# Performance work log

Hardware: AMD Instinct MI355X
Metric: run time of the kernel (lower is better)

Reference implementation:

```python
import math
import jax
import jax.numpy as jnp
from jax import lax

D_MODEL = 1024
BATCH = 4
SEQ = 4096
DEPTH = 4
DEC_BATCH = 2
DEC_SEQ = 16384

N_EVEN = (DEPTH + 1) // 2
N_ODD = DEPTH // 2
MIX_WIDTH = D_MODEL
S5_WIDTH = D_MODEL // 2
S5_GROUP = 16
S5_GROUPS = S5_WIDTH // S5_GROUP
S5_STATE = 64
RW_WIDTH = D_MODEL // 2
RW_HEAD = 64
RW_HEADS = RW_WIDTH // RW_HEAD
RW_LORA = 32
RW_DECAY_SCALE = math.exp(-0.5)
RW_GN_EPS = 64e-5
EVEN_IN = 2 * S5_WIDTH + 4 * RW_WIDTH + 2 * RW_LORA
EVEN_SPLITS = (S5_WIDTH, 2 * S5_WIDTH, 2 * S5_WIDTH + RW_WIDTH, 2 * S5_WIDTH + 2 * RW_WIDTH, 2 * S5_WIDTH + 3 * RW_WIDTH, 2 * S5_WIDTH + 4 * RW_WIDTH, 2 * S5_WIDTH + 4 * RW_WIDTH + RW_LORA)
HY_WIDTH = D_MODEL
HY_ORDER = 2
HY_BANDS = 16
HY_EMB = 1 + 2 * HY_BANDS
HY_HIDDEN = 64
HY_FAST_DECAY = 0.3
HY_SLOW_DECAY = 1.5
HY_DECAY_TARGET = 1e-2
LN_EPS = 1e-5
DN_ALPHA = (2 * DEPTH) ** 0.25
DN_BETA = (8 * DEPTH) ** -0.25


def layer_norm(x, g, b):
    xf = x.astype(jnp.float32)
    mean = jnp.mean(xf, -1, keepdims=True)
    var = jnp.mean(jnp.square(xf - mean), -1, keepdims=True)
    y = (xf - mean) * lax.rsqrt(var + LN_EPS) * g.astype(jnp.float32) + b.astype(jnp.float32)
    return y.astype(x.dtype)


def token_shift(x, mu):
    xp = jnp.pad(x, ((0, 0), (1, 1), (0, 0)))
    return x + mu * (0.5 * (xp[:, :-2] + xp[:, 2:]) - x)


def short_conv3(x, w, b):
    xp = jnp.pad(x, ((0, 0), (1, 1), (0, 0)))
    return xp[:, :-2] * w[0] + xp[:, 1:-1] * w[1] + xp[:, 2:] * w[2] + b


def diagonal_linear_scan(lam_bar, drive):
    decay = jnp.broadcast_to(lam_bar, (drive.shape[0], 1) + lam_bar.shape)

    def combine(left, right):
        a_l, b_l = left
        a_r, b_r = right
        return a_l * a_r, a_r * b_l + b_r

    _, states = lax.associative_scan(combine, (decay, drive), axis=0)
    return states


def s5_branch(u, p, i):
    f32 = jnp.float32
    bsz, L, _ = u.shape
    uf = u.astype(f32)
    b_mat = lax.complex(p["s5_b_re"][i].astype(f32), p["s5_b_im"][i].astype(f32))
    ug = uf.reshape(bsz, L, S5_GROUPS, S5_GROUP).astype(jnp.complex64)
    bu = jnp.einsum("blgp,gnp->lbgn", ug, b_mat)
    y = uf * p["s5_d"][i].astype(f32)
    for d in range(2):
        lam = lax.complex(p["s5_lambda_re"][i][d].astype(f32), p["s5_lambda_im"][i][d].astype(f32))
        dt = jnp.exp(p["s5_log_step"][i][d].astype(f32))[:, None]
        lam_bar = jnp.exp(lam * dt)
        drive = bu * ((lam_bar - 1.0) / lam)
        if d == 1:
            drive = jnp.flip(drive, 0)
        states = diagonal_linear_scan(lam_bar, drive)
        if d == 1:
            states = jnp.flip(states, 0)
        c_mat = lax.complex(p["s5_c_re"][i][d].astype(f32), p["s5_c_im"][i][d].astype(f32))
        y = y + jnp.einsum("lbgn,gpn->blgp", states, c_mat).real.reshape(bsz, L, S5_WIDTH)
    y = jax.nn.gelu(y)
    return y * jax.nn.sigmoid(y @ p["s5_glu_w"][i].astype(f32) + p["s5_glu_b"][i].astype(f32))


def rwkv7_scan(r, w, k, v, kk, b):
    bsz, L, H, N = r.shape

    def step(S, inp):
        r_t, w_t, k_t, v_t, kk_t, b_t = inp
        sa = jnp.einsum("bhvk,bhk->bhv", S, -kk_t)
        S = S * w_t[:, :, None, :] + sa[..., None] * b_t[:, :, None, :] + v_t[..., None] * k_t[:, :, None, :]
        y = jnp.einsum("bhvk,bhk->bhv", S, r_t)
        return S, y

    S0 = jnp.zeros((bsz, H, N, N), jnp.float32)
    xs = (jnp.moveaxis(r, 1, 0), jnp.moveaxis(w, 1, 0), jnp.moveaxis(k, 1, 0),
          jnp.moveaxis(v, 1, 0), jnp.moveaxis(kk, 1, 0), jnp.moveaxis(b, 1, 0))
    _, ys = lax.scan(step, S0, xs)
    return jnp.moveaxis(ys, 0, 1)


def rwkv7_branch(r, k, v, wd, ad, p, i):
    f32 = jnp.float32
    bsz, L, _ = r.shape
    hs = (bsz, L, RW_HEADS, RW_HEAD)
    mu = p["rw_mu_rkv"][i].astype(f32)
    mu_l = p["rw_mu_lora"][i].astype(f32)
    r = token_shift(r.astype(f32), mu[0])
    k = token_shift(k.astype(f32), mu[1])
    v = token_shift(v.astype(f32), mu[2])
    wt = jnp.tanh(token_shift(wd.astype(f32), mu_l[0]))
    at = token_shift(ad.astype(f32), mu_l[1])
    kk = (k * p["rw_k_k"][i].astype(f32)).reshape(hs)
    kk = kk / jnp.maximum(jnp.sqrt(jnp.sum(kk * kk, -1, keepdims=True)), 1e-12)
    rh = r.reshape(hs)
    vh = v.reshape(hs)
    k_a = p["rw_k_a"][i].astype(f32)
    outs = []
    for d in range(2):
        decay = jnp.exp(-RW_DECAY_SCALE * jax.nn.sigmoid(p["rw_w0"][i][d].astype(f32) + wt @ p["rw_w_up"][i][d].astype(f32)))
        a = jax.nn.sigmoid(p["rw_a0"][i][d].astype(f32) + at @ p["rw_a_up"][i].astype(f32))
        k_d = (k * (1.0 + (a - 1.0) * k_a)).reshape(hs)
        b_d = kk * a.reshape(hs)
        seq = (rh, decay.reshape(hs), k_d, vh, kk, b_d)
        if d == 1:
            seq = tuple(jnp.flip(t, 1) for t in seq)
        y_d = rwkv7_scan(*seq)
        outs.append(jnp.flip(y_d, 1) if d == 1 else y_d)
    y = outs[0] + outs[1]
    mean = jnp.mean(y, -1, keepdims=True)
    var = jnp.mean(jnp.square(y - mean), -1, keepdims=True)
    y = ((y - mean) * lax.rsqrt(var + RW_GN_EPS)).reshape(bsz, L, RW_WIDTH)
    y = y * p["rw_lnx_w"][i].astype(f32) + p["rw_lnx_b"][i].astype(f32)
    bonus = jnp.sum(rh * k.reshape(hs) * p["rw_r_k"][i].astype(f32), -1, keepdims=True) * vh
    return y + bonus.reshape(bsz, L, RW_WIDTH)


def even_mixer(x, p, i):
    f32 = jnp.float32
    proj = x @ p["ev_w_in"][i]
    u_a, z_a, r, k, v, z_b, wd, ad = jnp.split(proj, EVEN_SPLITS, axis=-1)
    y_a = s5_branch(u_a, p, i) * jax.nn.silu(z_a.astype(f32))
    y_b = rwkv7_branch(r, k, v, wd, ad, p, i) * jax.nn.silu(z_b.astype(f32))
    y = jnp.concatenate([y_a, y_b], axis=-1).astype(x.dtype)
    return y @ p["ev_w_out"][i]


def hyena_filters(L, p, i):
    f32 = jnp.float32
    t = jnp.linspace(0.0, 1.0, L, dtype=f32)[:, None]
    w = 2.0 * math.pi * jnp.arange(L, dtype=f32)[:, None] / L
    f = jnp.linspace(1e-4, HY_BANDS - 1, HY_BANDS, dtype=f32)[None, :]
    z = jnp.concatenate([t, jnp.cos(f * w), -jnp.sin(f * w)], axis=-1)
    freq = p["hy_f_freq"][i].astype(f32)
    h = jnp.sin(freq * (z @ p["hy_f_w1"][i].astype(f32) + p["hy_f_b1"][i].astype(f32)))
    h = jnp.sin(freq * (h @ p["hy_f_w2"][i].astype(f32) + p["hy_f_b2"][i].astype(f32)))
    h = (h @ p["hy_f_w3"][i].astype(f32)).reshape(L, 2, HY_ORDER, HY_WIDTH)
    deltas = jnp.abs(jnp.linspace(math.log(HY_DECAY_TARGET) / HY_SLOW_DECAY, math.log(HY_DECAY_TARGET) / HY_FAST_DECAY, HY_WIDTH, dtype=f32))
    h = h * jnp.exp(-t * deltas)[:, None, None, :]
    h = h * lax.rsqrt(jnp.sum(h * h, axis=(0, 1), keepdims=True))
    g = jnp.concatenate([h[:, 0], jnp.zeros((1, HY_ORDER, HY_WIDTH), f32), jnp.flip(h[1:, 1], 0)], axis=0)
    return jnp.fft.rfft(g, axis=0)


def hyena_mixer(x, p, i):
    f32 = jnp.float32
    bsz, L, _ = x.shape
    proj = x @ p["hy_w_in"][i]
    streams = short_conv3(proj[..., :3 * HY_WIDTH].astype(f32), p["hy_short_w"][i].astype(f32), p["hy_short_b"][i].astype(f32))
    v, x1, x2 = jnp.split(streams, 3, axis=-1)
    gate = proj[..., 3 * HY_WIDTH:].astype(f32)
    g_hat = hyena_filters(L, p, i)
    f_bias = p["hy_f_bias"][i].astype(f32)
    z = v
    for o, x_o in enumerate((x1, x2)):
        zc = jnp.fft.irfft(jnp.fft.rfft(z, n=2 * L, axis=1) * g_hat[:, o], n=2 * L, axis=1)[:, :L]
        z = x_o * (zc + z * f_bias[o])
    y = (z * jax.nn.silu(gate)).astype(x.dtype)
    return y @ p["hy_w_out"][i]


def encoder_trunk(x, p):
    for layer in range(DEPTH):
        i = layer // 2
        if layer % 2 == 0:
            f = even_mixer(x, p, i)
        else:
            f = hyena_mixer(x, p, i)
        x = layer_norm(DN_ALPHA * x + f, p["ln_g"][layer], p["ln_b"][layer])
    return x


def setup_inputs(seed: int = 0) -> dict:
    key = jax.random.key(seed)
    ks = iter(jax.random.split(key, 40))
    f32 = jnp.float32

    def nrm(shape, scale):
        return scale * jax.random.normal(next(ks), shape, f32)

    def unif(shape, lo, hi):
        return jax.random.uniform(next(ks), shape, f32, minval=lo, maxval=hi)

    NE, NO, G, N, P = N_EVEN, N_ODD, S5_GROUPS, S5_STATE, S5_GROUP
    return {
        "x_prompt": nrm((BATCH, SEQ, D_MODEL), 1.0),
        "x_sample": nrm((DEC_BATCH, DEC_SEQ, D_MODEL), 1.0),
        "ev_w_in": nrm((NE, D_MODEL, EVEN_IN), D_MODEL ** -0.5),
        "ev_w_out": nrm((NE, MIX_WIDTH, D_MODEL), DN_BETA * MIX_WIDTH ** -0.5),
        "s5_lambda_re": -0.5 * (1.0 + nrm((NE, 2, G, N), 0.02)),
        "s5_lambda_im": math.pi * jnp.arange(N, dtype=f32) + nrm((NE, 2, G, N), 0.01),
        "s5_log_step": unif((NE, 2, G), math.log(1e-3), math.log(1e-1)),
        "s5_b_re": nrm((NE, G, N, P), (2 * P) ** -0.5),
        "s5_b_im": nrm((NE, G, N, P), (2 * P) ** -0.5),
        "s5_c_re": nrm((NE, 2, G, P, N), (2 * N) ** -0.5),
        "s5_c_im": nrm((NE, 2, G, P, N), (2 * N) ** -0.5),
        "s5_d": nrm((NE, S5_WIDTH), 1.0),
        "s5_glu_w": nrm((NE, S5_WIDTH, S5_WIDTH), S5_WIDTH ** -0.5),
        "s5_glu_b": nrm((NE, S5_WIDTH), 0.01),
        "rw_mu_rkv": unif((NE, 3, RW_WIDTH), 0.0, 1.0),
        "rw_mu_lora": unif((NE, 2, RW_LORA), 0.0, 1.0),
        "rw_w0": jnp.linspace(-4.0, 2.0, RW_WIDTH, dtype=f32) + nrm((NE, 2, RW_WIDTH), 0.1),
        "rw_w_up": nrm((NE, 2, RW_LORA, RW_WIDTH), 0.1 * RW_LORA ** -0.5),
        "rw_a0": nrm((NE, 2, RW_WIDTH), 0.1),
        "rw_a_up": nrm((NE, RW_LORA, RW_WIDTH), 0.1 * RW_LORA ** -0.5),
        "rw_k_k": 0.85 + nrm((NE, RW_WIDTH), 0.02),
        "rw_k_a": 1.0 + nrm((NE, RW_WIDTH), 0.02),
# ... rest of the reference not shown
```

## Files before the change

kernel.hip:

```cpp
#include <hip/hip_runtime.h>
#include <hip/hip_cooperative_groups.h>
#include <cstdio>
#include <cstdint>
namespace cg = cooperative_groups;

#ifndef ONE_LAUNCH
#define ONE_LAUNCH 1
#endif

#define DEVI __device__ __forceinline__
constexpr int NT = 512;
constexpr int T = 49152;
constexpr int TPROMPT = 16384;
constexpr int LDS_BYTES = 133120;
constexpr int NPH_EVEN = 11, NPH_ODD = 6;
constexpr int NPHASES = 2 * (NPH_EVEN + NPH_ODD);

typedef __attribute__((ext_vector_type(8))) short bf16x8;
typedef __attribute__((ext_vector_type(4))) float f32x4;
typedef unsigned short ushort_t;
typedef float f32x2 __attribute__((ext_vector_type(2)));

struct Params { const float* in[38]; float* out; unsigned char* ws; int ph_lo; int ph_hi; };

// ... 876 lines not shown
#pragma unroll 8
      for (int j = 0; j < 64; ++j) {
        const float sv = Ss[v * 64 + j];
        const float4 pr = *(const float4*)(Ps + j * 64 + ks);
        acc.x += sv * pr.x; acc.y += sv * pr.y; acc.z += sv * pr.z; acc.w += sv * pr.w;
      }
      cur = acc;
    }
    __syncthreads();
  }
}

struct PostIn { float r[6], k[6], v[6], g[4], y[4]; };
DEVI void post_load(const ushort_t* __restrict__ PRW, const float* __restrict__ YR, int item, int lane, PostIn& o) {
  const int tok0 = (item >> 3) * 4, h = item & 7, cc = h * 64 + lane;
  int s0, L; seq_of(tok0, s0, L);
#pragma unroll
  for (int j = 0; j < 6; ++j) {
    const int tok = tok0 - 1 + j;
    o.r[j] = 0.f; o.k[j] = 0.f; o.v[j] = 0.f;
    if (tok >= s0 && tok < s0 + L) {
      const ushort_t* row = PRW + (size_t)tok * 2112;
      o.r[j] = bf2f(row[cc]); o.k[j] = bf2f(row[512 + cc]); o.v[j] = bf2f(row[1024 + cc]);
    }
  }
#pragma unroll
  for (int e = 0; e < 4; ++e) { o.g[e] = bf2f(PRW[(size_t)(tok0 + e) * 2112 + 1536 + cc]); o.y[e] = YR[(size_t)(tok0 + e) * 512 + cc]; }
}
__device__ void rwkv_post(const Params& p, int i) {
  const ushort_t* __restrict__ PRW = (const ushort_t*)(p.ws + OFF_PRW);
  const float* __restrict__ YR = (const float*)(p.ws + OFF_YS);
  ushort_t* __restrict__ Y = (ushort_t*)(p.ws + OFF_Y);
  const int lane = tidx() & 63, gw = bidx() * 8 + (tidx() >> 6), nw = gridDim.x * 8;
  PostIn cur, nxt;
  if (gw < (T / 4) * 8) post_load(PRW, YR, gw, lane, cur);
  for (int item = gw; item < (T / 4) * 8; item += nw) {
    const int tok0 = (item >> 3) * 4, h = item & 7, cc = h * 64 + lane;
    if (item + nw < (T / 4) * 8) post_load(PRW, YR, item + nw, lane, nxt);
    const float mur = p.in[I_MURKV][(i * 3 + 0) * 512 + cc], muk = p.in[I_MURKV][(i * 3 + 1) * 512 + cc], muv = p.in[I_MURKV][(i * 3 + 2) * 512 + cc];
    const float lw = p.in[I_LNXW][i * 512 + cc], lb = p.in[I_LNXB][i * 512 + cc], rk = p.in[I_RK][i * 512 + cc];
#pragma unroll
    for (int e = 0; e < 4; ++e) {
      const float rr = cur.r[e + 1] + mur * (0.5f * (cur.r[e] + cur.r[e + 2]) - cur.r[e + 1]);
      const float kx = cur.k[e + 1] + muk * (0.5f * (cur.k[e] + cur.k[e + 2]) - cur.k[e + 1]);
      const float vv = cur.v[e + 1] + muv * (0.5f * (cur.v[e] + cur.v[e + 2]) - cur.v[e + 1]);
      const float mean = wsum_fast(cur.y[e]) * (1.f / 64.f);
      const float dlt = cur.y[e] - mean;
      const float var = wsum_fast(dlt * dlt) * (1.f / 64.f);
      const float yn = dlt * __builtin_amdgcn_rsqf(var + 64e-5f) * lw + lb;
      const float bonus = wsum_fast(rr * kx * rk) * vv;
      Y[(size_t)(tok0 + e) * 1024 + 512 + cc] = f2bf((yn + bonus) * (cur.g[e] * fast_sigmoid(cur.g[e])));
    }
    cur = nxt;
  }
}

__device__ void hy_filter_mlp(const Params& p, int i) {
  float* H2 = (float*)(p.ws + OFF_H2);
  const int lane = tidx() & 63, gw = bidx() * 8 + (tidx() >> 6), nw = gridDim.x * 8;
  const float fr = p.in[I_FFREQ][i * 64 + lane], b1 = p.in[I_FB1][i * 64 + lane], b2 = p.in[I_FB2][i * 64 + lane];
  for (int row = gw; row < 20480; row += nw) {
    const int L = row < 4096 ? 4096 : 16384, t = row < 4096 ? row : row - 4096;
    const float w = 6.283185307179586f * (float)t / (float)L;
    float z = 0.f;
    if (lane == 0) z = (float)t / (float)(L - 1);
    else if (lane <= 32) {
      const int bi = (lane - 1) & 15;
      const float f = 1e-4f + (float)bi * ((15.f - 1e-4f) / 15.f);
      z = lane <= 16 ? cosf(f * w) : -sinf(f * w);
    }
    float a = b1;
#pragma unroll 3
    for (int k = 0; k < 33; ++k) a += __shfl(z, k) * p.in[I_FW1][((size_t)i * 33 + k) * 64 + lane];
    const float h1 = sinf(fr * a);
    float c = b2;
#pragma unroll 8
    for (int k = 0; k < 64; ++k) c += __shfl(h1, k) * p.in[I_FW2][((size_t)i * 64 + k) * 64 + lane];
    H2[(row < 4096 ? (size_t)0 : (size_t)4096 * 64) + (size_t)lane * L + t] = sinf(fr * c);
  }
}

DEVI constexpr int swz(int i) { return i ^ ((i & 32) ? 21 : 0) ^ ((i & 64) ? 26 : 0); }
DEVI int swzF(int t) { return (swz(t >> 1) << 1) | (t & 1); }
DEVI f32x2 cmul_pk(f32x2 a, float c, float sn) { return a * f32x2{c, c} + f32x2{-a.y, a.x} * f32x2{sn, sn}; }
template <int LOGN, int NSEQ>
__device__ void fft_dif(float2* buf_) {
  constexpr int N = 1 << LOGN;
  f32x2* buf = (f32x2*)buf_;
  const int tid = tidx();
#pragma unroll
  for (int ps = 0; ps < LOGN / 2; ++ps) {
    const int lh = LOGN - 1 - 2 * ps;
    const int h = 1 << lh, hh = h >> 1;
    const float inv2h = 1.f / (float)(2 * h);
#pragma unroll 4
    for (int qg = tid; qg < NSEQ * N / 4; qg += NT) {
      const int q = qg & (N / 4 - 1), sb = (qg >> (LOGN - 2)) << LOGN;
      const int pos = q & (hh - 1), grp = q >> (lh - 1);
      const int e0 = sb + swz((grp << (lh + 1)) + pos);
      const int o1 = swz(hh), o2 = swz(h), o3 = swz(h + hh);
      const f32x2 x0 = buf[e0], x1 = buf[e0 ^ o1], x2 = buf[e0 ^ o2], x3 = buf[e0 ^ o3];
      const float f1 = (float)pos * inv2h;
      const float c1 = __builtin_amdgcn_cosf(f1), s1 = -__builtin_amdgcn_sinf(f1);
      const float c2 = c1 * c1 - s1 * s1, s2 = 2.f * c1 * s1;
      const f32x2 a0 = x0 + x2, a1 = x1 + x3;
      const f32x2 a2 = cmul_pk(x0 - x2, c1, s1);
      const f32x2 t3 = cmul_pk(x1 - x3, c1, s1);
      const f32x2 a3 = f32x2{t3.y, -t3.x};
      buf[e0] = a0 + a1;
      buf[e0 ^ o1] = cmul_pk(a0 - a1, c2, s2);
      buf[e0 ^ o2] = a2 + a3;
      buf[e0 ^ o3] = cmul_pk(a2 - a3, c2, s2);
    }
    __syncthreads();
  }
}
template <int LOGN, int NSEQ>
__device__ void fft_dit_inv(float2* buf_) {
  constexpr int N = 1 << LOGN;
  f32x2* buf = (f32x2*)buf_;
  const int tid = tidx();
#pragma unroll
  for (int ps = 0; ps < LOGN / 2; ++ps) {
    const int lh = 2 * ps;
    const int h = 1 << lh;
    const float inv4h = 1.f / (float)(4 * h);
#pragma unroll 4
    for (int qg = tid; qg < NSEQ * N / 4; qg += NT) {
      const int q = qg & (N / 4 - 1), sb = (qg >> (LOGN - 2)) << LOGN;
      const int pos = q & (h - 1), grp = q >> lh;
      const int e0 = sb + swz((grp << (lh + 2)) + pos);
      const int o1 = swz(h), o2 = swz(2 * h), o3 = swz(3 * h);
      const f32x2 x0 = buf[e0], x1 = buf[e0 ^ o1], x2 = buf[e0 ^ o2], x3 = buf[e0 ^ o3];
      const float f2 = (float)pos * inv4h;
      const float c2 = __builtin_amdgcn_cosf(f2), s2 = __builtin_amdgcn_sinf(f2);
      const float c1 = c2 * c2 - s2 * s2, s1 = 2.f * c2 * s2;
      const f32x2 b1 = cmul_pk(x1, c1, s1), b3 = cmul_pk(x3, c1, s1);
      const f32x2 a0 = x0 + b1, a1 = x0 - b1, a2 = x2 + b3, a3 = x2 - b3;
      const f32x2 cc2 = cmul_pk(a2, c2, s2);
      const f32x2 t3 = cmul_pk(a3, c2, s2);
      const f32x2 cc3 = f32x2{-t3.y, t3.x};
      buf[e0] = a0 + cc2;
      buf[e0 ^ o2] = a0 - cc2;
      buf[e0 ^ o1] = a1 + cc3;
      buf[e0 ^ o3] = a1 - cc3;
    }
    __syncthreads();
  }
}
template <int LOGN, int NSEQ>
__device__ void spectrum_extract(const float2* buf, float4* __restrict__ GPa, float4* __restrict__ GPb, float scale_a, float scale_b) {
  constexpr int Lc = 1 << LOGN;
#pragma unroll 2
  for (int jg = tidx(); jg < NSEQ * Lc / 2; jg += NT) {
    const int j = jg & (Lc / 2 - 1), sq = jg >> (LOGN - 1), sb = sq << LOGN;
    float4* GP = sq ? GPb : GPa;
    const float scale = sq ? scale_b : scale_a;
    if (j == 0) {
      const float2 c = buf[sb], ch = buf[sb + 1];
      GP[0] = float4{(c.x + c.y) * scale, (c.x - c.y) * scale, ch.x * scale, -ch.y * scale};
    } else {
      const int pos = 2 * j;
      const int k = (int)(__brev((unsigned)pos) >> (32 - LOGN));
      const int p2 = pos ^ ((1 << (31 - __clz(pos))) - 1);
      const int sp1 = sb + swz(pos), sp2 = sb + swz(p2);
      float2 C1 = buf[sp1], C2 = buf[sp2];
      float2 E{0.5f * (C1.x + C2.x), 0.5f * (C1.y - C2.y)}, D{0.5f * (C1.x - C2.x), 0.5f * (C1.y + C2.y)};
      float2 O{D.y, -D.x};
      const float f = (float)k * (1.f / (float)(2 * Lc));
      const float wc = __builtin_amdgcn_cosf(f), wsn = -__builtin_amdgcn_sinf(f);
      float2 wO{wc * O.x - wsn * O.y, wc * O.y + wsn * O.x};
      GP[j] = float4{(E.x + wO.x) * scale, (E.y + wO.y) * scale, (E.x - wO.x) * scale, -(E.y - wO.y) * scale};
    }
  }
}
template <int LOGN, int NSEQ>
__device__ void spectrum_mul(float2* buf, const float4* __restrict__ GP) {
  constexpr int Lc = 1 << LOGN;
#pragma unroll 2
  for (int jg = tidx(); jg < NSEQ * Lc / 2; jg += NT) {
    const int j = jg & (Lc / 2 - 1), sb = (jg >> (LOGN - 1)) << LOGN;
    const float4 gp = GP[j];
    if (j == 0) {
      const float2 c = buf[sb], ch = buf[sb + 1];
      const float Y0 = (c.x + c.y) * gp.x, YL = (c.x - c.y) * gp.y;
      buf[sb] = float2{0.5f * (Y0 + YL), 0.5f * (Y0 - YL)};
      buf[sb + 1] = float2{ch.x * gp.z + ch.y * gp.w, ch.y * gp.z - ch.x * gp.w};
    } else {
      const int pos = 2 * j;
      const int k = (int)(__brev((unsigned)pos) >> (32 - LOGN));
      const int p2 = pos ^ ((1 << (31 - __clz(pos))) - 1);
      const int sp1 = sb + swz(pos), sp2 = sb + swz(p2);
      float2 C1 = buf[sp1], C2 = buf[sp2];
      float2 E{0.5f * (C1.x + C2.x), 0.5f * (C1.y - C2.y)}, D{0.5f * (C1.x - C2.x), 0.5f * (C1.y + C2.y)};
      float2 O{D.y, -D.x};
      const float f = (float)k * (1.f / (float)(2 * Lc));
      const float wc = __builtin_amdgcn_cosf(f), wsn = -__builtin_amdgcn_sinf(f);
      float2 wO{wc * O.x - wsn * O.y, wc * O.y + wsn * O.x};
      float2 X1{E.x + wO.x, E.y + wO.y}, X2{E.x - wO.x, -(E.y - wO.y)};
      float2 Y1{X1.x * gp.x - X1.y * gp.y, X1.x * gp.y + X1.y * gp.x};
      float2 Y2{X2.x * gp.z - X2.y * gp.w, X2.x * gp.w + X2.y * gp.z};
      float2 Ye{0.5f * (Y1.x + Y2.x), 0.5f * (Y1.y - Y2.y)};
      float2 Dd{0.5f * (Y1.x - Y2.x), 0.5f * (Y1.y + Y2.y)};
      float2 Yo{wc * Dd.x + wsn * Dd.y, wc * Dd.y - wsn * Dd.x};
      buf[sp1] = float2{Ye.x - Yo.y, Ye.y + Yo.x};
      buf[sp2] = float2{Ye.x + Yo.y, -Ye.y + Yo.x};
    }
  }
}

template <int LOGN>
__device__ void hy_conv_item(const Params& p, int i, int c, unsigned char* lds, bool dry) {
  constexpr int Lc = 1 << LOGN;
  constexpr int L = Lc;
  constexpr int NB = (LOGN == 14) ? 2 : 4;
  constexpr int NSEQ = (LOGN == 14) ? 1 : 4;
  constexpr int LOG8 = LOGN - 3;
  const int tid = tidx();
  float2* buf = (float2*)lds;
  float* bufF = (float*)lds;
  float* W3s = (float*)(lds + 131072);
  float* red = W3s + 256;
  float4* GS = (float4*)(p.ws + OFF_GS + (size_t)bidx() * 2 * GS_PER);
  float4* GS1 = GS + GS_PER / 16;
  float* G1tmp = (float*)GS1;
  float* Z1 = (float*)(p.ws + OFF_Z1 + (size_t)bidx() * 65536);
  const float* H2 = (const float*)(p.ws + OFF_H2) + (LOGN == 14 ? (size_t)4096 * 64 : 0);
  const ushort_t* PH = (const ushort_t*)(p.ws + OFF_PH);
  const float delta = 4.605170185988091f * (1.f / 1.5f + (1.f / 0.3f - 1.f / 1.5f) * (float)c / 1023.f);
  __syncthreads();
  if (tid < 256) {
    const int j = tid >> 2, col = tid & 3, o = col >> 1, dirr = col & 1;
    W3s[tid] = p.in[I_FW3][((size_t)i * 64 + j) * 4096 + (dirr * 2 + o) * 1024 + c];
  }
  __syncthreads();
  float ss0 = 0.f, ss1 = 0.f;
  for (int t0 = tid * 4; t0 < L; t0 += NT * 4) {
    float acc[4][4];
#pragma unroll
    for (int r = 0; r < 4; ++r)
#pragma unroll
      for (int cc = 0; cc < 4; ++cc) acc[r][cc] = 0.f;
#pragma unroll 1
    for (int jb = 0; jb < 64; jb += 16) {
      float4 hv[16];
#pragma unroll
      for (int jj = 0; jj < 16; ++jj) hv[jj] = *(const float4*)(H2 + (size_t)(jb + jj) * L + t0);
#pragma unroll
      for (int jj = 0; jj < 16; ++jj) {
        const float4 w = *(const float4*)(W3s + 4 * (jb + jj));
        acc[0][0] += hv[jj].x * w.x; acc[0][1] += hv[jj].x * w.y; acc[0][2] += hv[jj].x * w.z; acc[0][3] += hv[jj].x * w.w;
        acc[1][0] += hv[jj].y * w.x; acc[1][1] += hv[jj].y * w.y; acc[1][2] += hv[jj].y * w.z; acc[1][3] += hv[jj].y * w.w;
        acc[2][0] += hv[jj].z * w.x; acc[2][1] += hv[jj].z * w.y; acc[2][2] += hv[jj].z * w.z; acc[2][3] += hv[jj].z * w.w;
        acc[3][0] += hv[jj].w * w.x; acc[3][1] += hv[jj].w * w.y; acc[3][2] += hv[jj].w * w.z; acc[3][3] += hv[jj].w * w.w;
      }
    }
#pragma unroll
    for (int r = 0; r < 4; ++r) {
      const int t = t0 + r;
      const float dec = expf(-((float)t * (1.f / (float)(L - 1))) * delta);
      const float d0 = acc[r][0] * dec, d1 = acc[r][1] * dec, d2 = acc[r][2] * dec, d3 = acc[r][3] * dec;
      ss0 += d0 * d0 + d1 * d1;
      ss1 += d2 * d2 + d3 * d3;
      if (NSEQ >= 2) {
        bufF[swzF(t)] = d0; bufF[2 * L + swzF(t)] = d2;
        if (t >= 1) { bufF[swzF(2 * L - t)] = d1; bufF[2 * L + swzF(2 * L - t)] = d3; } else { bufF[swzF(L)] = 0.f; bufF[2 * L + swzF(L)] = 0.f; }
      } else {
        bufF[swzF(t)] = d0; G1tmp[t] = d2;
        if (t >= 1) { bufF[swzF(2 * L - t)] = d1; G1tmp[2 * L - t] = d3; } else { bufF[swzF(L)] = 0.f; G1tmp[L] = 0.f; }
      }
    }
  }
  ss0 = wsum(ss0); ss1 = wsum(ss1);
  if ((tid & 63) == 0) { red[tid >> 6] = ss0; red[8 + (tid >> 6)] = ss1; }
  __syncthreads();
  float tot0 = 0.f, tot1 = 0.f;
#pragma unroll
  for (int w = 0; w < 8; ++w) { tot0 += red[w]; tot1 += red[8 + w]; }
  const float sc0 = rsqrtf(tot0) * (1.f / (float)Lc), sc1 = rsqrtf(tot1) * (1.f / (float)Lc);
  if (NSEQ >= 2) {
    fft_dif<LOGN, 2>(buf);
    spectrum_extract<LOGN, 2>(buf, GS, GS1, sc0, sc1);
  } else {
    fft_dif<LOGN, 1>(buf);
    spectrum_extract<LOGN, 1>(buf, GS, GS, sc0, sc0);
    __syncthreads();
    for (int t = tid; t < L; t += NT) buf[swz(t)] = ((const float2*)G1tmp)[t];
    __syncthreads();
    fft_dif<LOGN, 1>(buf);
    spectrum_extract<LOGN, 1>(buf, GS1, GS1, sc1, sc1);
  }
  __threadfence_block();
  __syncthreads();
  const float* sw = p.in[I_HSW] + (size_t)i * 3 * 3072;
  const float* sbias = p.in[I_HSB] + (size_t)i * 3072;
  float cw[3][3], cb[3];
#pragma unroll
  for (int st = 0; st < 3; ++st) {
#pragma unroll
    for (int k = 0; k < 3; ++k) cw[st][k] = sw[k * 3072 + st * 1024 + c];
    cb[st] = sbias[st * 1024 + c];
  }
  const float fb0 = p.in[I_FBIAS][((size_t)i * 2 + 0) * 1024 + c], fb1 = p.in[I_FBIAS][((size_t)i * 2 + 1) * 1024 + c];
  auto conv8 = [&](const ushort_t* sp, int st, int t0, float* y) {
    const uint4 v = *(const uint4*)(sp + t0);
    const float xm = t0 > 0 ? bf2f(sp[t0 - 1]) : 0.f, xn = t0 + 8 < L ? bf2f(sp[t0 + 8]) : 0.f;
    const float x[10] = {xm, __uint_as_float(v.x << 16), __uint_as_float(v.x & 0xffff0000u), __uint_as_float(v.y << 16), __uint_as_float(v.y & 0xffff0000u),
                         __uint_as_float(v.z << 16), __uint_as_float(v.z & 0xffff0000u), __uint_as_float(v.w << 16), __uint_as_float(v.w & 0xffff0000u), xn};
#pragma unroll
    for (int j = 0; j < 8; ++j) y[j] = cw[st][0] * x[j] + cw[st][1] * x[j + 1] + cw[st][2] * x[j + 2] + cb[st];
  };
  for (int b0 = 0; b0 < NB; b0 += NSEQ) {
    __syncthreads();
    for (int w = tid; w < NSEQ * (L / 8); w += NT) {
      const int sq = w >> LOG8, t0 = (w & (L / 8 - 1)) * 8;
      const int s0 = (LOGN == 14) ? (TPROMPT + (b0 + sq) * 16384) : ((b0 + sq) * 4096);
      const ushort_t* pv = PH + (size_t)s0 * 1024 + (size_t)c * L;
      float y[8]; conv8(pv, 0, t0, y);
#pragma unroll
      for (int j = 0; j < 4; ++j) { buf[sq * Lc + swz((t0 >> 1) + j)] = float2{y[2 * j], y[2 * j + 1]}; buf[sq * Lc + swz(L / 2 + (t0 >> 1) + j)] = float2{0.f, 0.f}; }
    }
    __syncthreads();
    fft_dif<LOGN, NSEQ>(buf);
    spectrum_mul<LOGN, NSEQ>(buf, GS);
    __syncthreads();
    fft_dit_inv<LOGN, NSEQ>(buf);
    for (int w = tid; w < NSEQ * (L / 8); w += NT) {
      const int sq = w >> LOG8, t0 = (w & (L / 8 - 1)) * 8;
      const int s0 = (LOGN == 14) ? (TPROMPT + (b0 + sq) * 16384) : ((b0 + sq) * 4096);
      const ushort_t* pv = PH + (size_t)s0 * 1024 + (size_t)c * L;
      const ushort_t* px1 = pv + (size_t)T * 1024;
      float z0[8], xa[8]; conv8(pv, 0, t0, z0); conv8(px1, 1, t0, xa);
      float z1[8];
#pragma unroll
      for (int j = 0; j < 4; ++j) {
        const int e = sq * Lc + swz((t0 >> 1) + j);
        const float2 zc = buf[e];
        z1[2 * j] = xa[2 * j] * (zc.x + z0[2 * j] * fb0); z1[2 * j + 1] = xa[2 * j + 1] * (zc.y + z0[2 * j + 1] * fb0);
        buf[e] = float2{z1[2 * j], z1[2 * j + 1]};
        buf[sq * Lc + swz(L / 2 + (t0 >> 1) + j)] = float2{0.f, 0.f};
      }
      *(float4*)(Z1 + sq * L + t0) = float4{z1[0], z1[1], z1[2], z1[3]};
      *(float4*)(Z1 + sq * L + t0 + 4) = float4{z1[4], z1[5], z1[6], z1[7]};
    }
    __syncthreads();
    fft_dif<LOGN, NSEQ>(buf);
    spectrum_mul<LOGN, NSEQ>(buf, GS1);
    __syncthreads();
    fft_dit_inv<LOGN, NSEQ>(buf);
    for (int w = tid; w < NSEQ * (L / 8); w += NT) {
      const int sq = w >> LOG8, t0 = (w & (L / 8 - 1)) * 8;
      const int s0 = (LOGN == 14) ? (TPROMPT + (b0 + sq) * 16384) : ((b0 + sq) * 4096);
      const ushort_t* px2 = PH + (size_t)s0 * 1024 + (size_t)c * L + (size_t)2 * T * 1024;
      ushort_t* pg = (ushort_t*)px2 + (size_t)T * 1024;
      float xb[8]; conv8(px2, 2, t0, xb);
      const float4 za = *(const float4*)(Z1 + sq * L + t0), zb = *(const float4*)(Z1 + sq * L + t0 + 4);
      const float z1[8] = {za.x, za.y, za.z, za.w, zb.x, zb.y, zb.z, zb.w};
      const uint4 gv = *(const uint4*)(pg + t0);
      const unsigned gw[4] = {gv.x, gv.y, gv.z, gv.w};
      unsigned o[4];
#pragma unroll
      for (int j = 0; j < 4; ++j) {
        const float2 zc = buf[sq * Lc + swz((t0 >> 1) + j)];
        const float g0 = __uint_as_float(gw[j] << 16), g1 = __uint_as_float(gw[j] & 0xffff0000u);
        const float y0 = xb[2 * j] * (zc.x + z1[2 * j] * fb1) * (g0 * fast_sigmoid(g0));
        const float y1 = xb[2 * j + 1] * (zc.y + z1[2 * j + 1] * fb1) * (g1 * fast_sigmoid(g1));
        o[j] = pack2(y0, y1);
      }
      if (!dry) *(uint4*)(pg + t0) = uint4{o[0], o[1], o[2], o[3]};
    }
  }
}

__device__ void hy_conv_phase(const Params& p, int i, unsigned char* lds, bool dry = false) {
  for (int it = bidx(); it < 2048; it += gridDim.x) {
    if (it < 1024) hy_conv_item<14>(p, i, it, lds, dry);
    else hy_conv_item<12>(p, i, it - 1024, lds, dry);
    __syncthreads();
  }
}

__device__ void prep_even(const Params& p, int i, unsigned char* lds) {
  ushort_t* WB = (ushort_t*)(p.ws + OFF_WB);
  ushort_t* WinT = WB; ushort_t* WoutT = WB + 3328 * 1024; ushort_t* GluT = WoutT + 1024 * 1024;
  transpose_bf16(p.in[I_EWIN] + (size_t)i * 1024 * 3136, WinT, 1024, 3136, lds);
  zero_fill(WinT + 3136 * 1024, 192 * 1024);
  transpose_bf16(p.in[I_EWOUT] + (size_t)i * 1024 * 1024, WoutT, 1024, 1024, lds);
  transpose_bf16(p.in[I_GLUW] + (size_t)i * 512 * 512, GluT, 512, 512, lds);
}
__device__ void prep_odd(const Params& p, int i, unsigned char* lds) {
  ushort_t* WB = (ushort_t*)(p.ws + OFF_WB);
  transpose_bf16(p.in[I_HWIN] + (size_t)i * 1024 * 4096, WB, 1024, 4096, lds);
  transpose_bf16(p.in[I_HWOUT] + (size_t)i * 1024 * 1024, WB + 4096 * 1024, 1024, 1024, lds);
  hy_filter_mlp(p, i);
}
#ifndef PROBE_MASK
#define PROBE_MASK 0
#endif
#ifndef PH_MASK
#define PH_MASK 0x1ffff
#endif
#define PHM(n) ((PH_MASK >> (n)) & 1)
DEVI void run_phase(const Params& p, int ph, unsigned char* lds, bool dry = false) {
  const int layer = ph < NPH_EVEN ? 0 : ph < NPH_EVEN + NPH_ODD ? 1 : ph < 2 * NPH_EVEN + NPH_ODD ? 2 : 3;
  const int base = layer == 0 ? 0 : layer == 1 ? NPH_EVEN : layer == 2 ? NPH_EVEN + NPH_ODD : 2 * NPH_EVEN + NPH_ODD;
  const int sp = ph - base, i = layer >> 1;
  unsigned char* ws = p.ws;
  ushort_t* WB = (ushort_t*)(ws + OFF_WB);
  if ((layer & 1) == 0) {
    ushort_t* WinT = WB; ushort_t* WoutT = WB + 3328 * 1024; ushort_t* GluT = WoutT + 1024 * 1024;
    switch (sp) {
      case 0: if (PHM(0)) {
        prep_even(p, 0, lds);
        xb_convert(p, (ushort_t*)(ws + OFF_Y));
        } break;
      case 1: if (PHM(1)) run_gemm(lds, (const ushort_t*)(ws + OFF_Y), 1024, WinT, 3328, 1024, pg8::EpiEvenIn{(ushort_t*)(ws + OFF_PS5), (ushort_t*)(ws + OFF_PRW)}); break;
      case 2: if (PHM(2)) s5_passA(p, i, lds); break;
      case 3: if (PHM(3)) s5_passC(p, i, lds); break;
      case 4: if (PHM(4)) run_gemm(lds, (const ushort_t*)(ws + OFF_Y) + 512, 1024, GluT, 512, 512, pg8::EpiGlu{(ushort_t*)(ws + OFF_Y), (const ushort_t*)(ws + OFF_PS5), p.in[I_GLUB] + i * 512}); break;
      case 5: if (PHM(5)) rwkv_scan1(p, i, lds); break;
      case 6: if (PHM(6)) rwkv_carry(p, lds, dry); break;
      case 7: if (PHM(7)) rwkv_scan3(p, i, lds, dry); break;
      case 8: if (PHM(8)) rwkv_post(p, i); break;
      case 9: if (PHM(9)) run_gemm(lds, (const ushort_t*)(ws + OFF_Y), 1024, WoutT, 1024, 1024, pg8::EpiF16{(ushort_t*)(ws + OFF_PRW)}); break;
      case 10: if (PHM(10)) { if (!dry) prep_odd(p, i, lds); ln_phase(p, layer, (const ushort_t*)(ws + OFF_PRW), (ushort_t*)(ws + OFF_XB_ODD), dry); } break;
    }
  } else {
    ushort_t* HinT = WB; ushort_t* HoutT = WB + 4096 * 1024;
    switch (sp) {
      case 0: break;
      case 1: if (PHM(12)) run_gemm(lds, (const ushort_t*)(ws + OFF_XB_ODD), 1024, HinT, 4096, 1024, pg8::EpiHyIn{(ushort_t*)(ws + OFF_PH)}); break;
      case 2: if (PHM(13)) hy_conv_phase(p, i, lds, dry); break;
      case 3: if (PHM(14)) hy_transpose((const ushort_t*)(ws + OFF_PH + 3 * SZ1), (ushort_t*)(ws + OFF_PH), lds); break;
      case 4: if (PHM(15)) run_gemm(lds, (const ushort_t*)(ws + OFF_PH), 1024, HoutT, 1024, 1024, pg8::EpiF16{(ushort_t*)(ws + OFF_PH + SZ1)}); break;
      case 5: if (PHM(16)) { if (!dry && layer < 3) prep_even(p, i + 1, lds); ln_phase(p, layer, (const ushort_t*)(ws + OFF_PH + SZ1), layer < 3 ? (ushort_t*)(ws + OFF_Y) : (ushort_t*)nullptr, dry); } break;
    }
  }
}

#define LAS __attribute__((address_space(3)))
#define XB_TMO      128
#define XB_XCNT(j)  (256  + 64 * (j))
#define XB_XSUB(j)  (1280 + 64 * (j))
#define XB_XGEN(j)  (2304 + 64 * (j))
#define XB_TOP      3328
#define XB_TOPGEN   3392
#define XCD_BAR_WORDS 3456
#define XB_SPIN_CAP (1u << 18)
#define LAS __attribute__((address_space(3)))

__device__ __forceinline__ unsigned xb_ld(unsigned* p)              { return __hip_atomic_load(p, __ATOMIC_RELAXED, __HIP_MEMORY_SCOPE_AGENT); }
__device__ __forceinline__ unsigned xb_add(unsigned* p, unsigned v) { return __hip_atomic_fetch_add(p, v, __ATOMIC_RELAXED, __HIP_MEMORY_SCOPE_AGENT); }
__device__ __forceinline__ unsigned xb_xcc_id() { return (unsigned)__builtin_amdgcn_s_getreg((3 << 11) | 20) & 0xFu; }
#define XB_SPIN(cond, bar) do { unsigned _sp = 0; while (cond) { __builtin_amdgcn_s_sleep(1); \
    if ((++_sp & 255u) == 0u) { if (xb_ld(&(bar)[XB_TMO])) break; if (_sp > XB_SPIN_CAP) { atomicAdd(&(bar)[XB_TMO], 1u); break; } } } } while (0)

struct XcdBarrier {
    unsigned* bar; unsigned x;
    volatile LAS unsigned* st;
};

__device__ __forceinline__ XcdBarrier xcd_barrier_post(unsigned* bar, volatile LAS unsigned* st) {
    XcdBarrier b; b.bar = bar; b.x = xb_xcc_id(); b.st = st;
    if (threadIdx.x == 0) (void)xb_add(&bar[XB_XCNT(b.x)], 1u);
    return b;
}
__device__ __forceinline__ void xcd_barrier_complete(unsigned* bar, unsigned x, unsigned& nloc, unsigned& nx) {
    const unsigned G = gridDim.x * gridDim.y * gridDim.z;
    unsigned sum, cnt, mine, sp = 0u;
    for (;;) {
        sum = 0u; cnt = 0u; mine = 0u;
#pragma unroll
        for (unsigned j = 0; j < 16; ++j) { const unsigned c = xb_ld(&bar[XB_XCNT(j)]); sum += c; cnt += (c > 0u) ? 1u : 0u; mine = (j == x) ? c : mine; }
        if (sum == G) break;
        __builtin_amdgcn_s_sleep(1);
        if ((++sp & 255u) == 0u) { if (xb_ld(&bar[XB_TMO])) break; if (sp > XB_SPIN_CAP) { atomicAdd(&bar[XB_TMO], 1u); break; } }
    }
    nloc = mine > 0u ? mine : 1u; nx = cnt > 0u ? cnt : 1u;
}

__device__ __forceinline__ void xcd_barrier(const XcdBarrier& b) {
    asm volatile("s_waitcnt vmcnt(0)" ::: "memory");
    __syncthreads();
    if (threadIdx.x == 0) {
        unsigned* bar = b.bar;
        __builtin_amdgcn_s_waitcnt(0);
        unsigned nloc = b.st[0], nx = b.st[1];
        if (nloc == 0u) { xcd_barrier_complete(bar, b.x, nloc, nx); b.st[0] = nloc; b.st[1] = nx; }
        const unsigned old = xb_add(&bar[XB_XSUB(b.x)], 1u);
        const unsigned gen = old / nloc;
        if (old + 1u == (gen + 1u) * nloc) {
            __builtin_amdgcn_fence(__ATOMIC_RELEASE, "agent");
            asm volatile("s_waitcnt vmcnt(0)" ::: "memory");
            const unsigned og = xb_add(&bar[XB_TOP], 1u);
            const unsigned tg = og / nx;
            if (og + 1u == (tg + 1u) * nx) xb_add(&bar[XB_TOPGEN], 1u);
            else XB_SPIN(xb_ld(&bar[XB_TOPGEN]) == tg, bar);
            __builtin_amdgcn_fence(__ATOMIC_ACQUIRE, "agent");
            xb_add(&bar[XB_XGEN(b.x)], 1u);
            asm volatile("s_waitcnt vmcnt(0)" ::: "memory");
        } else {
            XB_SPIN(xb_ld(&bar[XB_XGEN(b.x)]) == gen, bar);
            __builtin_amdgcn_fence(__ATOMIC_ACQUIRE, "agent");
            asm volatile("s_waitcnt vmcnt(0)" ::: "memory");
        }
    }
    __syncthreads();
}


#if ONE_LAUNCH
__global__ void __launch_bounds__(NT) fwd_kernel(Params p) {
  extern __shared__ __attribute__((aligned(16))) unsigned char lds[];
#if ONE_LAUNCH
  cg::grid_group grid = cg::this_grid();
#endif
#if ONE_LAUNCH
  volatile LAS unsigned* xb_st = (volatile LAS unsigned*)(lds + LDS_BYTES - 16);
  if (threadIdx.x < 2) xb_st[threadIdx.x] = 0u;
  __syncthreads();
  const XcdBarrier xb = xcd_barrier_post((unsigned*)(p.ws + OFF_BAR), xb_st);
#endif
  for (int ph = p.ph_lo; ph < p.ph_hi; ++ph) {
    if (ph == NPH_EVEN || ph == NPH_EVEN + NPH_ODD || ph == 2 * NPH_EVEN + NPH_ODD) continue;
    int reps = 1;
#if PROBE_MASK
    {
      const int lyr = ph < NPH_EVEN ? 0 : ph < NPH_EVEN + NPH_ODD ? 1 : ph < 2 * NPH_EVEN + NPH_ODD ? 2 : 3;
      const int bs = lyr == 0 ? 0 : lyr == 1 ? NPH_EVEN : lyr == 2 ? NPH_EVEN + NPH_ODD : 2 * NPH_EVEN + NPH_ODD;
      const int idx = (lyr & 1) ? NPH_EVEN + (ph - bs) : (ph - bs);
      if ((PROBE_MASK >> idx) & 1) reps = 2;
    }
#endif
    for (int rep = 0; rep < reps; ++rep) {
      run_phase(p, ph, lds, rep + 1 < reps);
#if ONE_LAUNCH
      if (ph + 1 < p.ph_hi || rep + 1 < reps) { if (ph == p.ph_lo && rep == 0) grid.sync(); else xcd_barrier(xb); }
#endif
    }
  }
}
#endif

#if !ONE_LAUNCH
template <int PH> __global__ void __launch_bounds__(NT) phase_kernel(Params p) {
  extern __shared__ __attribute__((aligned(16))) unsigned char lds[];
  run_phase(p, PH, lds);
}
typedef void (*kfn_t)(Params);
#define PK(n) phase_kernel<n>
static kfn_t k_tab[NPHASES] = {PK(0), PK(1), PK(2), PK(3), PK(4), PK(5), PK(6), PK(7), PK(8), PK(9), PK(10), PK(11), PK(12), PK(13), PK(14), PK(15),
                               PK(16), PK(17), PK(18), PK(19), PK(20), PK(21), PK(22), PK(23), PK(24), PK(25), PK(26), PK(27), PK(28), PK(29), PK(30), PK(31), PK(32), PK(33)};
#endif

extern "C" void kernel_launch(void* const* d_in, const int* in_sizes, int n_in, void* d_out, int out_size, void* d_ws, size_t ws_size,
                              hipStream_t stream) {
  static int grid_blocks = 0;
  if (!grid_blocks) {
    if (n_in != 38 || ws_size < WS_NEED || out_size != T * 1024) {
      fprintf(stderr, "kernel_launch: unexpected shapes n_in=%d ws=%zu out=%d\n", n_in, ws_size, out_size);
      grid_blocks = -1; return;
    }
    int dev = 0, cus = 0, per_cu = 0;
    (void)hipGetDevice(&dev);
    (void)hipDeviceGetAttribute(&cus, hipDeviceAttributeMultiprocessorCount, dev);
#if ONE_LAUNCH
    if (hipFuncSetAttribute((const void*)fwd_kernel, hipFuncAttributeMaxDynamicSharedMemorySize, LDS_BYTES) != hipSuccess) {
      fprintf(stderr, "kernel_launch: hipFuncSetAttribute failed\n"); grid_blocks = -1; return;
    }
    (void)hipOccupancyMaxActiveBlocksPerMultiprocessor(&per_cu, (const void*)fwd_kernel, NT, LDS_BYTES);
#else
    for (int ph = 0; ph < NPHASES; ++ph)
      if (hipFuncSetAttribute((const void*)k_tab[ph], hipFuncAttributeMaxDynamicSharedMemorySize, LDS_BYTES) != hipSuccess) {
        fprintf(stderr, "kernel_launch: hipFuncSetAttribute failed\n"); grid_blocks = -1; return;
      }
    per_cu = 1;
#endif
    if (per_cu < 1) { fprintf(stderr, "kernel_launch: occupancy query returned %d\n", per_cu); per_cu = 1; }
    grid_blocks = cus * per_cu;
    if (grid_blocks > 256) grid_blocks = 256;
    if (grid_blocks < 1) grid_blocks = 256;
  }
  if (grid_blocks < 0) return;
  Params p{};
  for (int k = 0; k < 38; ++k) p.in[k] = (const float*)d_in[k];
  p.out = (float*)d_out; p.ws = (unsigned char*)d_ws;
#if ONE_LAUNCH
  if (hipMemsetAsync((unsigned char*)d_ws + OFF_BAR, 0, 16384, stream) != hipSuccess) { fprintf(stderr, "kernel_launch: memset of barrier words failed\n"); return; }
  p.ph_lo = 0; p.ph_hi = NPHASES;
  void* args[] = {&p};
  hipError_t e = hipLaunchCooperativeKernel((const void*)fwd_kernel, dim3(grid_blocks), dim3(NT), args, LDS_BYTES, stream);
  if (e != hipSuccess) fprintf(stderr, "cooperative launch failed: %s (grid %d)\n", hipGetErrorString(e), grid_blocks);
#else
  for (int ph = 0; ph < NPHASES; ++ph) {
    p.ph_lo = ph; p.ph_hi = ph + 1;
    hipLaunchKernelGGL(k_tab[ph], dim3(grid_blocks), dim3(NT), LDS_BYTES, stream, p);
  }
#endif
}
```

Before: 11.61 ms.

## Keep Hyena conv inputs in registers and prefetch loads ahead of FFT passes

Restructures the Hyena long-convolution item so each thread loads its fixed set of bf16 input tiles (v, x1, x2, gate) into registers once. The v and x1 loads are issued before the barrier, and the x2 and gate loads before the second FFT, so global latency can overlap with LDS work. The Z1 scratch round-trip through global memory is replaced by register arrays, and v is no longer reloaded twice. This raises register pressure and can reduce occupancy, and it assumes the thread count tiles the work exactly.

```diff
diff --git a/kernel.hip b/kernel.hip
--- a/kernel.hip
+++ b/kernel.hip
@@ -1202,72 +1202,80 @@
     cb[st] = sbias[st * 1024 + c];
   }
   const float fb0 = p.in[I_FBIAS][((size_t)i * 2 + 0) * 1024 + c], fb1 = p.in[I_FBIAS][((size_t)i * 2 + 1) * 1024 + c];
-  auto conv8 = [&](const ushort_t* sp, int st, int t0, float* y) {
-    const uint4 v = *(const uint4*)(sp + t0);
-    const float xm = t0 > 0 ? bf2f(sp[t0 - 1]) : 0.f, xn = t0 + 8 < L ? bf2f(sp[t0 + 8]) : 0.f;
-    const float x[10] = {xm, __uint_as_float(v.x << 16), __uint_as_float(v.x & 0xffff0000u), __uint_as_float(v.y << 16), __uint_as_float(v.y & 0xffff0000u),
-                         __uint_as_float(v.z << 16), __uint_as_float(v.z & 0xffff0000u), __uint_as_float(v.w << 16), __uint_as_float(v.w & 0xffff0000u), xn};
+  struct Raw8 { uint4 v; float xm, xn; };
+  auto ld8 = [&](const ushort_t* sp, int t0) -> Raw8 {
+    Raw8 r; r.v = *(const uint4*)(sp + t0);
+    r.xm = t0 > 0 ? bf2f(sp[t0 - 1]) : 0.f; r.xn = t0 + 8 < L ? bf2f(sp[t0 + 8]) : 0.f;
+    return r;
+  };
+  auto cv8 = [&](const Raw8& r, int st, float* y) {
+    const float x[10] = {r.xm, __uint_as_float(r.v.x << 16), __uint_as_float(r.v.x & 0xffff0000u), __uint_as_float(r.v.y << 16), __uint_as_float(r.v.y & 0xffff0000u),
+                         __uint_as_float(r.v.z << 16), __uint_as_float(r.v.z & 0xffff0000u), __uint_as_float(r.v.w << 16), __uint_as_float(r.v.w & 0xffff0000u), r.xn};
 #pragma unroll
     for (int j = 0; j < 8; ++j) y[j] = cw[st][0] * x[j] + cw[st][1] * x[j + 1] + cw[st][2] * x[j + 2] + cb[st];
   };
+  constexpr int NIT = NSEQ * (L / 8) / NT;
+  static_assert(NIT * NT == NSEQ * (L / 8), "elementwise passes assume an exact thread tiling");
   for (int b0 = 0; b0 < NB; b0 += NSEQ) {
-    __syncthreads();
-    for (int w = tid; w < NSEQ * (L / 8); w += NT) {
-      const int sq = w >> LOG8, t0 = (w & (L / 8 - 1)) * 8;
-      const int s0 = (LOGN == 14) ? (TPROMPT + (b0 + sq) * 16384) : ((b0 + sq) * 4096);
-      const ushort_t* pv = PH + (size_t)s0 * 1024 + (size_t)c * L;
-      float y[8]; conv8(pv, 0, t0, y);
-#pragma unroll
-      for (int j = 0; j < 4; ++j) { buf[sq * Lc + swz((t0 >> 1) + j)] = float2{y[2 * j], y[2 * j + 1]}; buf[sq * Lc + swz(L / 2 + (t0 >> 1) + j)] = float2{0.f, 0.f}; }
+    Raw8 rv[NIT], rx1[NIT];
+    const ushort_t* pvp[NIT];
+    int sqv[NIT], t0v[NIT];
+#pragma unroll
+    for (int k = 0; k < NIT; ++k) {
+      const int w = tid + k * NT;
+      sqv[k] = w >> LOG8; t0v[k] = (w & (L / 8 - 1)) * 8;
+      const int s0 = (LOGN == 14) ? (TPROMPT + (b0 + sqv[k]) * 16384) : ((b0 + sqv[k]) * 4096);
+      pvp[k] = PH + (size_t)s0 * 1024 + (size_t)c * L;
+      rv[k] = ld8(pvp[k], t0v[k]);
+      rx1[k] = ld8(pvp[k] + (size_t)T * 1024, t0v[k]);
+    }
+    __syncthreads();
+#pragma unroll
+    for (int k = 0; k < NIT; ++k) {
+      float y[8]; cv8(rv[k], 0, y);
+#pragma unroll
+      for (int j = 0; j < 4; ++j) { buf[sqv[k] * Lc + swz((t0v[k] >> 1) + j)] = float2{y[2 * j], y[2 * j + 1]}; buf[sqv[k] * Lc + swz(L / 2 + (t0v[k] >> 1) + j)] = float2{0.f, 0.f}; }
     }
     __syncthreads();
     fft_dif<LOGN, NSEQ>(buf);
     spectrum_mul<LOGN, NSEQ>(buf, GS);
     __syncthreads();
     fft_dit_inv<LOGN, NSEQ>(buf);
-    for (int w = tid; w < NSEQ * (L / 8); w += NT) {
-      const int sq = w >> LOG8, t0 = (w & (L / 8 - 1)) * 8;
-      const int s0 = (LOGN == 14) ? (TPROMPT + (b0 + sq) * 16384) : ((b0 + sq) * 4096);
-      const ushort_t* pv = PH + (size_t)s0 * 1024 + (size_t)c * L;
-      const ushort_t* px1 = pv + (size_t)T * 1024;
-      float z0[8], xa[8]; conv8(pv, 0, t0, z0); conv8(px1, 1, t0, xa);
-      float z1[8];
+    float z1[NIT][8];
+#pragma unroll
+    for (int k = 0; k < NIT; ++k) {
+      float z0[8], xa[8]; cv8(rv[k], 0, z0); cv8(rx1[k], 1, xa);
 #pragma unroll
       for (int j = 0; j < 4; ++j) {
-        const int e = sq * Lc + swz((t0 >> 1) + j);
+        const int e = sqv[k] * Lc + swz((t0v[k] >> 1) + j);
         const float2 zc = buf[e];
-        z1[2 * j] = xa[2 * j] * (zc.x + z0[2 * j] * fb0); z1[2 * j + 1] = xa[2 * j + 1] * (zc.y + z0[2 * j + 1] * fb0);
-        buf[e] = float2{z1[2 * j], z1[2 * j + 1]};
-        buf[sq * Lc + swz(L / 2 + (t0 >> 1) + j)] = float2{0.f, 0.f};
-      }
-      *(float4*)(Z1 + sq * L + t0) = float4{z1[0], z1[1], z1[2], z1[3]};
-      *(float4*)(Z1 + sq * L + t0 + 4) = float4{z1[4], z1[5], z1[6], z1[7]};
-    }
+        z1[k][2 * j] = xa[2 * j] * (zc.x + z0[2 * j] * fb0); z1[k][2 * j + 1] = xa[2 * j + 1] * (zc.y + z0[2 * j + 1] * fb0);
+        buf[e] = float2{z1[k][2 * j], z1[k][2 * j + 1]};
+        buf[sqv[k] * Lc + swz(L / 2 + (t0v[k] >> 1) + j)] = float2{0.f, 0.f};
+      }
+    }
+    Raw8 rx2[NIT]; uint4 gvv[NIT];
+#pragma unroll
+    for (int k = 0; k < NIT; ++k) { rx2[k] = ld8(pvp[k] + (size_t)2 * T * 1024, t0v[k]); gvv[k] = *(const uint4*)(pvp[k] + (size_t)3 * T * 1024 + t0v[k]); }
     __syncthreads();
     fft_dif<LOGN, NSEQ>(buf);
     spectrum_mul<LOGN, NSEQ>(buf, GS1);
     __syncthreads();
     fft_dit_inv<LOGN, NSEQ>(buf);
-    for (int w = tid; w < NSEQ * (L / 8); w += NT) {
-      const int sq = w >> LOG8, t0 = (w & (L / 8 - 1)) * 8;
-      const int s0 = (LOGN == 14) ? (TPROMPT + (b0 + sq) * 16384) : ((b0 + sq) * 4096);
-      const ushort_t* px2 = PH + (size_t)s0 * 1024 + (size_t)c * L + (size_t)2 * T * 1024;
-      ushort_t* pg = (ushort_t*)px2 + (size_t)T * 1024;
-      float xb[8]; conv8(px2, 2, t0, xb);
-      const float4 za = *(const float4*)(Z1 + sq * L + t0), zb = *(const float4*)(Z1 + sq * L + t0 + 4);
-      const float z1[8] = {za.x, za.y, za.z, za.w, zb.x, zb.y, zb.z, zb.w};
-      const uint4 gv = *(const uint4*)(pg + t0);
-      const unsigned gw[4] = {gv.x, gv.y, gv.z, gv.w};
+#pragma unroll
+    for (int k = 0; k < NIT; ++k) {
+      float xb[8]; cv8(rx2[k], 2, xb);
+      const unsigned gw[4] = {gvv[k].x, gvv[k].y, gvv[k].z, gvv[k].w};
       unsigned o[4];
 #pragma unroll
       for (int j = 0; j < 4; ++j) {
-        const float2 zc = buf[sq * Lc + swz((t0 >> 1) + j)];
+        const float2 zc = buf[sqv[k] * Lc + swz((t0v[k] >> 1) + j)];
         const float g0 = __uint_as_float(gw[j] << 16), g1 = __uint_as_float(gw[j] & 0xffff0000u);
-        const float y0 = xb[2 * j] * (zc.x + z1[2 * j] * fb1) * (g0 * fast_sigmoid(g0));
-        const float y1 = xb[2 * j + 1] * (zc.y + z1[2 * j + 1] * fb1) * (g1 * fast_sigmoid(g1));
+        const float y0 = xb[2 * j] * (zc.x + z1[k][2 * j] * fb1) * (g0 * fast_sigmoid(g0));
+        const float y1 = xb[2 * j + 1] * (zc.y + z1[k][2 * j + 1] * fb1) * (g1 * fast_sigmoid(g1));
         o[j] = pack2(y0, y1);
       }
-      if (!dry) *(uint4*)(pg + t0) = uint4{o[0], o[1], o[2], o[3]};
+      if (!dry) *(uint4*)((ushort_t*)pvp[k] + (size_t)3 * T * 1024 + t0v[k]) = uint4{o[0], o[1], o[2], o[3]};
     }
   }
 }
```

Result: no change. 11.52 ms (-0.8%).
